# Optimization experiments

Measured on AMD Instinct MI355X. Metric: run time of the kernel, lower is better.

The kernel has to match this reference:

```python
"""Two-layer hybrid decoder trunk (YOCO-style dual path).

Layer 0: pre-RMSNorm -> single combined input projection [S5 input | SiLU gate] ->
  S5 complex-diagonal SSM (64 channel groups of 16, one 64-dim complex state per group,
  ZOH discretisation, associative scan over positions) -> GELU -> GLU -> * SiLU(gate) ->
  output projection -> residual; then gated per-layer input embedding.
Shared K/V: computed once from the residual stream after the last A layer (RMSNorm,
  key projection with per-head QK-norm, value projection).
Layer 1: pre-RMSNorm -> single combined projection [queries | SiLU gate] -> QK-norm ->
  causal differential attention (two softmax maps, learned lambda) with a T5 relative
  position bias table shared by all layers, swept in 128-query blocks -> per-head RMSNorm
  * (1 - lambda_init) -> * SiLU(gate) -> output projection -> residual; then gated
  per-layer input embedding.
Inputs: x (BATCH, SEQ, D_MODEL), p (DEPTH, BATCH, SEQ, 256), plus weights.
Output: (BATCH, SEQ, D_MODEL).
"""
import math
import jax, jax.numpy as jnp
from jax import lax

D_MODEL = 1024
BATCH = 8
SEQ = 4096
DEPTH = 2

N_A = DEPTH // 2
N_B = DEPTH - N_A
PLE_DIM = 256
SSM_WIDTH = D_MODEL
SSM_GROUP = 16
SSM_GROUPS = SSM_WIDTH // SSM_GROUP
SSM_STATE = 64
SSM_CHUNK = 128
DT_MIN = 0.001
DT_MAX = 0.1
HEAD_DIM = 64
V_DIM = 2 * HEAD_DIM
N_HEADS = D_MODEL // V_DIM
ATTN_WIDTH = N_HEADS * V_DIM
Q_BLOCK = 128
REL_BUCKETS = 32
REL_MAX_EXACT = REL_BUCKETS // 2
REL_MAX_DIST = 128
EPS = 1e-6
NEG_INF = -1e30


def rmsnorm(x, g=None):
    xf = x.astype(jnp.float32)
    y = xf * lax.rsqrt(jnp.mean(xf * xf, axis=-1, keepdims=True) + EPS)
    if g is not None:
        y = y * g.astype(jnp.float32)
    return y.astype(x.dtype)


def cmul(ar, ai, br, bi):
    return ar * br - ai * bi, ar * bi + ai * br


def s5_scan(u, lam_re, lam_im, log_dt, b_re, b_im, c_re, c_im, d):
    f32 = jnp.float32
    bsz, seq, _ = u.shape
    uf = u.astype(f32).reshape(bsz, seq, SSM_GROUPS, SSM_GROUP)
    dt = jnp.exp(log_dt.astype(f32))[:, None]
    lr, li = lam_re.astype(f32), lam_im.astype(f32)
    mag = jnp.exp(lr * dt)
    ab_re, ab_im = mag * jnp.cos(li * dt), mag * jnp.sin(li * dt)
    den = lr * lr + li * li
    nr, ni = ab_re - 1.0, ab_im
    f_re = (nr * lr + ni * li) / den
    f_im = (ni * lr - nr * li) / den
    bb_re, bb_im = cmul(f_re[..., None], f_im[..., None], b_re.astype(f32), b_im.astype(f32))
    cr, ci = c_re.astype(f32), c_im.astype(f32)
    n_chunks = seq // SSM_CHUNK
    u_chunks = uf.reshape(bsz, n_chunks, SSM_CHUNK, SSM_GROUPS, SSM_GROUP).transpose(1, 0, 2, 3, 4)
    a_shape = (bsz, SSM_CHUNK, SSM_GROUPS, SSM_STATE)
    a_re = jnp.broadcast_to(ab_re, a_shape)
    a_im = jnp.broadcast_to(ab_im, a_shape)

    def combine(e1, e2):
        a1r, a1i, b1r, b1i = e1
        a2r, a2i, b2r, b2i = e2
        ar, ai = cmul(a2r, a2i, a1r, a1i)
        br, bi = cmul(a2r, a2i, b1r, b1i)
        return ar, ai, br + b2r, bi + b2i

    def chunk_step(carry, uc):
        h_re, h_im = carry
        bu_re = jnp.einsum('btgc,gpc->btgp', uc, bb_re)
        bu_im = jnp.einsum('btgc,gpc->btgp', uc, bb_im)
        pr, pi, sr, si = lax.associative_scan(combine, (a_re, a_im, bu_re, bu_im), axis=1)
        hr, hi = cmul(pr, pi, h_re[:, None], h_im[:, None])
        sr, si = sr + hr, si + hi
        y = jnp.einsum('btgp,gcp->btgc', sr, cr) - jnp.einsum('btgp,gcp->btgc', si, ci)
        return (sr[:, -1], si[:, -1]), y

    init = (jnp.zeros((bsz, SSM_GROUPS, SSM_STATE), f32), jnp.zeros((bsz, SSM_GROUPS, SSM_STATE), f32))
    _, ys = lax.scan(chunk_step, init, u_chunks)
    y = ys.transpose(1, 0, 2, 3, 4).reshape(bsz, seq, SSM_WIDTH)
    y = y + d.astype(f32) * uf.reshape(bsz, seq, SSM_WIDTH)
    return y.astype(u.dtype)


def ssm_layer(x, norm_g, w_in, lam_re, lam_im, log_dt, b_re, b_im, c_re, c_im, d, w_glu, w_out):
    h = rmsnorm(x, norm_g)
    u, z = jnp.split(h @ w_in, 2, axis=-1)
    y = jax.nn.gelu(s5_scan(u, lam_re, lam_im, log_dt, b_re, b_im, c_re, c_im, d))
    ga, gb = jnp.split(y @ w_glu, 2, axis=-1)
    y = ga * jax.nn.sigmoid(gb)
    return (y * jax.nn.silu(z)) @ w_out


def shared_kv(x, kv_norm_g, w_k, w_v, k_norm_g):
    bsz, seq, _ = x.shape
    h = rmsnorm(x, kv_norm_g)
    k = rmsnorm((h @ w_k).reshape(bsz, seq, N_HEADS, 2, HEAD_DIM), k_norm_g)
    v = (h @ w_v).reshape(bsz, seq, N_HEADS, V_DIM)
    return k, v


def rel_bucket(rel):
    n = jnp.maximum(rel, 0)
    nf = jnp.maximum(n, 1).astype(jnp.float32)
    large = REL_MAX_EXACT + (jnp.log(nf / REL_MAX_EXACT) / math.log(REL_MAX_DIST / REL_MAX_EXACT)
                             * (REL_BUCKETS - REL_MAX_EXACT)).astype(jnp.int32)
    large = jnp.minimum(large, REL_BUCKETS - 1)
    return jnp.where(n < REL_MAX_EXACT, n, large)


def diff_attn_layer(x, k, v, rel_bias, layer_idx, norm_g, w_in, q_norm_g,
                    lam_q1, lam_k1, lam_q2, lam_k2, subln_g, w_out):
    f32 = jnp.float32
    bsz, seq, _ = x.shape
    h = rmsnorm(x, norm_g)
    q, z = jnp.split(h @ w_in, 2, axis=-1)
    q = rmsnorm(q.reshape(bsz, seq, N_HEADS, 2, HEAD_DIM), q_norm_g)
    lam_init = 0.8 - 0.6 * math.exp(-0.3 * layer_idx)
    lam = (jnp.exp(jnp.sum(lam_q1.astype(f32) * lam_k1.astype(f32)))
           - jnp.exp(jnp.sum(lam_q2.astype(f32) * lam_k2.astype(f32))) + lam_init)
    n_blocks = seq // Q_BLOCK
    qb = q.reshape(bsz, n_blocks, Q_BLOCK, N_HEADS, 2, HEAD_DIM).transpose(1, 0, 2, 3, 4, 5)
    k_pos = jnp.arange(seq, dtype=jnp.int32)
    scale = HEAD_DIM ** -0.5
    table = rel_bias.astype(f32)

    def block(args):
        q_blk, blk = args
        q_pos = blk * Q_BLOCK + jnp.arange(Q_BLOCK, dtype=jnp.int32)
        rel = q_pos[:, None] - k_pos[None, :]
        bias = table[rel_bucket(rel)].transpose(2, 0, 1)
        s = jnp.einsum('bqhcd,bkhcd->bchqk', q_blk, k, preferred_element_type=f32) * scale + bias
        s = jnp.where(rel >= 0, s, NEG_INF)
        pm = jax.nn.softmax(s, axis=-1)
        attn = pm[:, 0] - lam * pm[:, 1]
        return jnp.einsum('bhqk,bkhe->bqhe', attn.astype(v.dtype), v)

    o = lax.map(block, (qb, jnp.arange(n_blocks, dtype=jnp.int32)))
    o = o.transpose(1, 0, 2, 3, 4).reshape(bsz, seq, N_HEADS, V_DIM)
    o = (rmsnorm(o, subln_g) * (1.0 - lam_init)).reshape(bsz, seq, ATTN_WIDTH)
    return (o * jax.nn.silu(z)) @ w_out


def per_layer_embed(x, p_i, w_proj, w_gate):
    return x + jax.nn.sigmoid(rmsnorm(x) @ w_gate) * (p_i @ w_proj)


def setup_inputs(seed: int = 0) -> dict:
    key = jax.random.key(seed)
    ks = iter(jax.random.split(key, 40))

    def nrm(shape, std):
        return jax.random.normal(next(ks), shape, jnp.float32) * std

    def gain(shape):
        return 1.0 + nrm(shape, 0.02)

    E, G, P, C = SSM_WIDTH, SSM_GROUPS, SSM_STATE, SSM_GROUP
    inp = {}
    inp['x'] = nrm((BATCH, SEQ, D_MODEL), 1.0)
    inp['p'] = nrm((DEPTH, BATCH, SEQ, PLE_DIM), 1.0)
    inp['a_norm_g'] = gain((N_A, D_MODEL))
    inp['a_w_in'] = nrm((N_A, D_MODEL, 2 * E), D_MODEL ** -0.5)
    inp['a_lam_re'] = -0.5 + nrm((N_A, G, P), 0.01)
    inp['a_lam_im'] = jnp.float32(math.pi) * jnp.arange(P, dtype=jnp.float32) + nrm((N_A, G, P), 0.01)
    inp['a_log_dt'] = jax.random.uniform(next(ks), (N_A, G), jnp.float32, math.log(DT_MIN), math.log(DT_MAX))
    inp['a_b_re'] = nrm((N_A, G, P, C), (2 * C) ** -0.5)
    inp['a_b_im'] = nrm((N_A, G, P, C), (2 * C) ** -0.5)
    inp['a_c_re'] = nrm((N_A, G, C, P), 0.5)
    inp['a_c_im'] = nrm((N_A, G, C, P), 0.5)
    inp['a_d'] = nrm((N_A, E), 1.0)
    inp['a_w_glu'] = nrm((N_A, E, 2 * E), E ** -0.5)
    inp['a_w_out'] = nrm((N_A, E, D_MODEL), E ** -0.5)
    inp['kv_norm_g'] = gain((D_MODEL,))
    inp['w_k'] = nrm((D_MODEL, N_HEADS * 2 * HEAD_DIM), D_MODEL ** -0.5)
    inp['w_v'] = nrm((D_MODEL, N_HEADS * V_DIM), D_MODEL ** -0.5)
    inp['k_norm_g'] = gain((HEAD_DIM,))
    inp['b_norm_g'] = gain((N_B, D_MODEL))
    inp['b_w_in'] = nrm((N_B, D_MODEL, N_HEADS * 2 * HEAD_DIM + ATTN_WIDTH), D_MODEL ** -0.5)
    inp['b_q_norm_g'] = gain((N_B, HEAD_DIM))
    inp['b_lam_q1'] = nrm((N_B, HEAD_DIM), 0.1)
    inp['b_lam_k1'] = nrm((N_B, HEAD_DIM), 0.1)
    inp['b_lam_q2'] = nrm((N_B, HEAD_DIM), 0.1)
    inp['b_lam_k2'] = nrm((N_B, HEAD_DIM), 0.1)
    inp['b_subln_g'] = gain((N_B, V_DIM))
    inp['b_w_out'] = nrm((N_B, ATTN_WIDTH, D_MODEL), ATTN_WIDTH ** -0.5)
    inp['rel_bias'] = nrm((REL_BUCKETS, N_HEADS), 0.5)
    inp['ple_w_proj'] = nrm((DEPTH, PLE_DIM, D_MODEL), 0.5 * PLE_DIM ** -0.5)
    inp['ple_w_gate'] = nrm((DEPTH, D_MODEL, D_MODEL), D_MODEL ** -0.5)
    return inp


def reference(x, p, a_norm_g, a_w_in, a_lam_re, a_lam_im, a_log_dt, a_b_re, a_b_im,
              a_c_re, a_c_im, a_d, a_w_glu, a_w_out, kv_norm_g, w_k, w_v, k_norm_g,
              b_norm_g, b_w_in, b_q_norm_g, b_lam_q1, b_lam_k1, b_lam_q2, b_lam_k2,
              b_subln_g, b_w_out, rel_bias, ple_w_proj, ple_w_gate):
    k = v = None
    for i in range(DEPTH):
        if i < N_A:
            j = i
            x = x + ssm_layer(x, a_norm_g[j], a_w_in[j], a_lam_re[j], a_lam_im[j], a_log_dt[j],
                              a_b_re[j], a_b_im[j], a_c_re[j], a_c_im[j], a_d[j], a_w_glu[j], a_w_out[j])
        else:
            if i == N_A:
                k, v = shared_kv(x, kv_norm_g, w_k, w_v, k_norm_g)
            j = i - N_A
            x = x + diff_attn_layer(x, k, v, rel_bias, i, b_norm_g[j], b_w_in[j], b_q_norm_g[j],
                                    b_lam_q1[j], b_lam_k1[j], b_lam_q2[j], b_lam_k2[j],
                                    b_subln_g[j], b_w_out[j])
        x = per_layer_embed(x, p[i], ple_w_proj[i], ple_w_gate[i])
    return x
```

## Files before the change

### kernel.hip

```cpp
#include <hip/hip_runtime.h>
#include <hip/hip_cooperative_groups.h>
#include <cstdio>
#include <cstdint>
#include <cmath>
namespace cg = cooperative_groups;

#ifndef MK_N_LAUNCHES
#define MK_N_LAUNCHES 1
#endif

#ifndef PROBE_MASK
#define PROBE_MASK 0
#endif

#define LAS __attribute__((address_space(3)))
typedef unsigned short bf16_t;
typedef short bf16x8 __attribute__((ext_vector_type(8)));
typedef short s16x4 __attribute__((ext_vector_type(4)));
typedef float f32x2 __attribute__((ext_vector_type(2)));
typedef float f32x4 __attribute__((ext_vector_type(4)));
typedef float f32x16 __attribute__((ext_vector_type(16)));
typedef unsigned u32x2 __attribute__((ext_vector_type(2)));
typedef unsigned u32x4 __attribute__((ext_vector_type(4)));
typedef __bf16 bf16x2_t __attribute__((ext_vector_type(2)));
// ... 723 lines not shown
        glds16(nk + (long)nt1 * 8192, (unsigned)__builtin_amdgcn_readfirstlane(kdst + 2 * SLOTB)); glds16(nk + (long)nt1 * 8192 + 512, (unsigned)__builtin_amdgcn_readfirstlane(kdst + 2 * SLOTB + 1024));
        const bf16_t* Qn = P.q + ((long)(nbh >> 3) * SEQ + nqb * 128 + wq * 32 + r32) * DM + (nbh & 7) * 128 + cmap * 64 + hi * 8;
#pragma unroll
        for (int d0 = 0; d0 < 4; ++d0) qr[d0] = *(const bf16x8*)(Qn + d0 * 16);
    }
    LAS float* ex = (LAS float*)(shm + LDS_EX) + wq * 4096;
    {
        LAS float* exs = ex + cmap * 2048;
#pragma unroll
        for (int e2 = 0; e2 < 2; ++e2)
#pragma unroll
            for (int r = 0; r < 16; ++r) exs[(e2 * 16 + r) * 64 + lane] = (cmap ? o[e2][r] : o[2 + e2][r]) * rl[r];
    }
    asm volatile("s_waitcnt lgkmcnt(0)\n\ts_barrier" ::: "memory");
    float vk[2][16], ssq[16];
    {   const LAS float* exr = ex + (cmap ^ 1) * 2048;
#pragma unroll
        for (int r = 0; r < 16; ++r) ssq[r] = 0.f;
#pragma unroll
        for (int e2 = 0; e2 < 2; ++e2)
#pragma unroll
            for (int r = 0; r < 16; ++r) { const float mine = (cmap ? o[2 + e2][r] : o[e2][r]) * rl[r], oth = exr[(e2 * 16 + r) * 64 + lane];
                const float v = cmap ? oth - mine : mine - oth; vk[e2][r] = v; ssq[r] += v * v; }
    }
#pragma unroll
    for (int r = 0; r < 16; ++r) ssq[r] = rowsum32(ssq[r]);
    if (r32 == 0) {
#pragma unroll
        for (int r = 0; r < 16; ++r) wsf[hi * 16 + r] = ssq[r];
    }
    asm volatile("s_waitcnt lgkmcnt(0)\n\ts_barrier" ::: "memory");
    { const LAS float* wsp = (const LAS float*)(shm + LDS_WSF) + (wid ^ 4) * 64 + hi * 16;
#pragma unroll
      for (int r = 0; r < 16; ++r) ssq[r] = rsqrtf((ssq[r] + wsp[r]) * (1.0f / 128.0f) + EPS) * (1.0f - LAM_INIT); }
#pragma unroll
    for (int e2 = 0; e2 < 2; ++e2) { const float gsub = P.subln[cmap * 64 + e2 * 32 + r32];
#pragma unroll
        for (int r = 0; r < 16; ++r) ex[crow(r, hi) * 128 + cmap * 64 + e2 * 32 + r32] = vk[e2][r] * ssq[r] * gsub; }
    asm volatile("s_waitcnt lgkmcnt(0)" ::: "memory");
#pragma unroll
    for (int i = 0; i < 4; ++i) { const int pc = lane + 64 * i; const LAS f32x4* sp = (const LAS f32x4*)(ex + (pc >> 3) * 128 + cmap * 64 + (pc & 7) * 8);
        f32x4 z0, z1; unpack8(zq[i], z0, z1);
        *(u32x4*)(P.og + gbase + (size_t)(pc >> 3) * DM + (pc & 7) * 8) = pack8(sp[0] * z0, sp[1] * z1); }
}
#undef SBAR
#undef WAIT_BAR

__device__ __forceinline__ void unit_of(int U, int vcu, int G, int& bh, int& qb) {
    if (G == 256) {
        const int k = U >> 8, x = vcu >> 5, c = vcu & 31; bh = x * 8 + k;
        qb = (k & 1) ? 31 - ((c + 4 * (k - 1)) & 31) : ((c + 4 * k) & 31);
    } else { bh = U >> 5; qb = U & 31; }
}
__device__ __forceinline__ void attn_tables(const Params& P, LAS unsigned char* shm) {
    LAS float* misc = (LAS float*)(shm + LDS_MISC);
    if (threadIdx.x < 64) {
        const int l = threadIdx.x;
        const float s1 = wave_sum(P.lq1[l] * P.lk1[l]), s2 = wave_sum(P.lq2[l] * P.lk2[l]);
        if (l == 0) misc[0] = expf(s1) - expf(s2) + LAM_INIT;
    }
    for (int e = threadIdx.x; e < 8 * 129; e += 512) { const int hh = e / 129, i = e - hh * 129, n = i - 1;
        ((LAS float*)(shm + LDS_BT))[hh * BT_STRIDE + i] = (i == 0) ? -INFINITY : (P.rel_bias[t5_bucket(n) * NH + hh] - P.rel_bias[31 * NH + hh]) * LOG2E; }
}
__device__ __forceinline__ void attn_phase(const Params& P, LAS unsigned char* shm, int vcu, int G, bool tables_ready) {
    LAS float* misc = (LAS float*)(shm + LDS_MISC);
    if (!tables_ready) {
    if (threadIdx.x < 64) {
        const int l = threadIdx.x;
        const float s1 = wave_sum(P.lq1[l] * P.lk1[l]), s2 = wave_sum(P.lq2[l] * P.lk2[l]);
        if (l == 0) misc[0] = expf(s1) - expf(s2) + LAM_INIT;
    }
    for (int e = threadIdx.x; e < 8 * 129; e += 512) { const int hh = e / 129, i = e - hh * 129, n = i - 1;
        ((LAS float*)(shm + LDS_BT))[hh * BT_STRIDE + i] = (i == 0) ? -INFINITY : (P.rel_bias[t5_bucket(n) * NH + hh] - P.rel_bias[31 * NH + hh]) * LOG2E; }
    }
    __syncthreads();
    const float lam = misc[0];
    bool first = true; bf16x8 qr[4];
#pragma unroll
    for (int d0 = 0; d0 < 4; ++d0) qr[d0] = bf16x8{};
    if (__builtin_amdgcn_readfirstlane((int)(threadIdx.x >> 6)) >= 4) __builtin_amdgcn_s_setprio(1);
    for (int U = vcu; U < 2048; U += G) {
        int bh, qb, nbh = 0, nqb = 0; unit_of(U, vcu, G, bh, qb);
        const bool has_next = (U + G < 2048); if (has_next) unit_of(U + G, vcu, G, nbh, nqb);
        attn_unit(P, bh, qb, shm, lam, first, has_next, nbh, nqb, qr); first = false;
    }
    __builtin_amdgcn_s_setprio(0);
}
}

struct Args { const float* in[30]; float* out; unsigned char* ws; int ph_lo, ph_hi; };

constexpr int LDS_BYTES = 147456;

__device__ __forceinline__ void transpose_item(const float* W, int ldsrc, int scol0, const float* gain, bf16_t* WT, int K, int nrow0, int k0, LAS float* scr, int lane) {
    float wv[32];
#pragma unroll
    for (int i = 0; i < 32; ++i) wv[i] = W[(size_t)(k0 + 2 * i + (lane >> 5)) * ldsrc + scol0 + (lane & 31)];
#pragma unroll
    for (int i = 0; i < 32; ++i) { const int kk = 2 * i + (lane >> 5); float v = wv[i]; if (gain) v *= gain[k0 + kk]; scr[kk * 33 + (lane & 31)] = v; }
    asm volatile("s_waitcnt lgkmcnt(0)" ::: "memory");
    const int c = lane & 7;
#pragma unroll
    for (int j = 0; j < 4; ++j) { const int n = (lane >> 3) + 8 * j; const LAS float* s = scr + (8 * c) * 33 + n;
        u32x4 o; o.x = cvtpk(s[0 * 33], s[1 * 33]); o.y = cvtpk(s[2 * 33], s[3 * 33]); o.z = cvtpk(s[4 * 33], s[5 * 33]); o.w = cvtpk(s[6 * 33], s[7 * 33]);
        *(u32x4*)(WT + (size_t)(nrow0 + n) * K + k0 + 8 * c) = o; }
    asm volatile("s_waitcnt lgkmcnt(0)" ::: "memory");
}
__device__ __forceinline__ void cpow(float lr, float li, float dt, float n, float& re, float& im) { const float mag = __expf(lr * dt * n), ang = li * dt * n; re = mag * __cosf(ang); im = mag * __sinf(ang); }
__device__ __forceinline__ void zoh_f(float lr, float li, float dt, float& fr_, float& fi_) {
    const float x = lr * dt, y = li * dt, ex = __expf(x), sh = __sinf(0.5f * y);
    const float nr = expm1f(x) * __cosf(y) - 2.0f * sh * sh, ni = ex * __sinf(y), den = lr * lr + li * li;
    fr_ = (nr * lr + ni * li) / den; fi_ = (ni * lr - nr * li) / den;
}

__device__ __forceinline__ void prologue(const Args& a, LAS unsigned char* lds, int vcu, int G) {
    const int tid = threadIdx.x, lane = tid & 63, wave = __builtin_amdgcn_readfirstlane(tid >> 6);
    const int gw = vcu * 8 + wave, NGW = G * 8;
    unsigned char* ws = a.ws;
    const float *lam_re = a.in[4], *lam_im = a.in[5], *log_dt = a.in[6], *b_re = a.in[7], *b_im = a.in[8], *c_re = a.in[9], *c_im = a.in[10], *dvec = a.in[11];
    bf16_t* bts = (bf16_t*)(ws + WS_BTS); bf16_t* w1s = (bf16_t*)(ws + WS_W1S);
    constexpr int N_D3 = NG * TC, N_D1 = NG * TC, N_D2 = NG * TC, N_D4 = NG * TC, N_D5 = 64, TG = TC * GC, N_X = M / 8;
    constexpr int T_IN0 = 16 * 64, T_GLU = 16 * 64, T_SQ = 16 * 32, T_PRJ = 4 * 32, T_QKV = 16 * 128;
    constexpr int N_T = T_IN0 + T_GLU + 4 * T_SQ + 2 * T_PRJ + T_QKV;
    constexpr int O_D1 = N_D3, O_D2 = O_D1 + N_D1, O_D4 = O_D2 + N_D2, O_D5 = O_D4 + N_D4, O_T = O_D5 + N_D5, O_X = O_T + N_T, N_ALL = O_X + N_X;
    LAS float* scr = (LAS float*)(lds + wave * 16384);
    static_assert(N_ALL == 229 * 64, "item blocks");
    for (int it0 = gw; it0 < N_ALL; it0 += NGW) {
// ... 48 lines not shown
            *(u32x4*)di = (u32x4){cvtpk(vi[0], vi[1]), cvtpk(vi[2], vi[3]), cvtpk(vi[4], vi[5]), cvtpk(vi[6], vi[7])};
            *(u32x4*)(di + 8) = (u32x4){cvtpk(vi[8], vi[9]), cvtpk(vi[10], vi[11]), cvtpk(vi[12], vi[13]), cvtpk(vi[14], vi[15])};
        } else if (it < O_D4) {
            const int r = it - O_D2, g = r / TC, t = r % TC, p = lane; const float dt = __expf(log_dt[g]);
            const float lr = lam_re[g * NP + p], li = lam_im[g * NP + p];
            float ar, ai; cpow(lr, li, dt, (float)(t + 1), ar, ai);
            float crv[GC], civ[GC];
#pragma unroll
            for (int c = 0; c < GC; ++c) { crv[c] = c_re[(g * GC + c) * NP + p]; civ[c] = c_im[(g * GC + c) * NP + p]; }
#pragma unroll
            for (int c = 0; c < GC; ++c) { const float cr = crv[c], ci = civ[c];
                bf16_t* d = bts + ((size_t)g * TG + t * GC + c) * KX; d[p] = f2bf(cr * ar - ci * ai); d[64 + p] = f2bf(-(cr * ai + ci * ar)); }
        } else if (it < O_D5) {
            const int r = it - O_D4, g = r / TC, t = r % TC; const int npc = (TC - 1 - t) * 2;
            for (int idx = lane; idx < GC * npc; idx += 64) { const int c = idx / npc, pc = idx - c * npc;
                *(u32x4*)(bts + ((size_t)g * TG + t * GC + c) * KX + 128 + (t + 1) * GC + pc * 8) = (u32x4){0u, 0u, 0u, 0u}; }
        } else if (it < O_T) {
            const int g = it - O_D5, p = lane; float ar, ai; cpow(lam_re[g * NP + p], lam_im[g * NP + p], __expf(log_dt[g]), (float)TC, ar, ai);
            float* at = (float*)(ws + WS_AT); at[(g * NP + p) * 2] = ar; at[(g * NP + p) * 2 + 1] = ai;
        } else if (it < O_X) {
            int r = it - O_T;
            if (r < T_IN0) { const int kb = r >> 6, nb = r & 63; transpose_item(a.in[3], 2048, 32 * nb, a.in[2], (bf16_t*)(ws + WS_W_IN0), 1024, 32 * nb, 64 * kb, scr, lane); continue; } r -= T_IN0;
            if (r < T_GLU) { const int kb = r >> 6, nb = r & 63, n0 = 32 * nb; transpose_item(a.in[12], 2048, ((n0 >> 7) & 1) * 1024 + 128 * (n0 >> 8) + (n0 & 127), nullptr, (bf16_t*)(ws + WS_W_GLU), 1024, n0, 64 * kb, scr, lane); continue; } r -= T_GLU;
            if (r < T_SQ) { transpose_item(a.in[13], 1024, 32 * (r & 31), nullptr, (bf16_t*)(ws + WS_W_OUT0), 1024, 32 * (r & 31), 64 * (r >> 5), scr, lane); continue; } r -= T_SQ;
            if (r < T_SQ) { transpose_item(a.in[29], 1024, 32 * (r & 31), nullptr, (bf16_t*)(ws + WS_W_GATE0), 1024, 32 * (r & 31), 64 * (r >> 5), scr, lane); continue; } r -= T_SQ;
            if (r < T_SQ) { transpose_item(a.in[26], 1024, 32 * (r & 31), nullptr, (bf16_t*)(ws + WS_W_OUT1), 1024, 32 * (r & 31), 64 * (r >> 5), scr, lane); continue; } r -= T_SQ;
            if (r < T_SQ) { transpose_item(a.in[29] + (size_t)DM * DM, 1024, 32 * (r & 31), nullptr, (bf16_t*)(ws + WS_W_GATE1), 1024, 32 * (r & 31), 64 * (r >> 5), scr, lane); continue; } r -= T_SQ;
            if (r < T_PRJ) { transpose_item(a.in[28], 1024, 32 * (r & 31), nullptr, (bf16_t*)(ws + WS_W_PROJ0), 256, 32 * (r & 31), 64 * (r >> 5), scr, lane); continue; } r -= T_PRJ;
            if (r < T_PRJ) { transpose_item(a.in[28] + (size_t)PLE * DM, 1024, 32 * (r & 31), nullptr, (bf16_t*)(ws + WS_W_PROJ1), 256, 32 * (r & 31), 64 * (r >> 5), scr, lane); continue; } r -= T_PRJ;
            { const int kb = r >> 7, nb = r & 127, n0 = 32 * nb, type = n0 >> 10, within = n0 & 1023;
              const int scol = 256 * (within >> 8) + 64 * ((within >> 5) & 3) + 32 * ((within >> 7) & 1);
              const float* src = type == 0 ? a.in[15] : (type == 1 ? a.in[16] : a.in[19]); const int ld = type < 2 ? 1024 : 2048;
              const float* gain = type < 2 ? a.in[14] : a.in[18];
              transpose_item(src, ld, scol + (type == 3 ? 1024 : 0), gain, (bf16_t*)(ws + WS_W_QKV), 1024, n0, 64 * kb, scr, lane); }
        } else {
            const int r0 = (it - O_X) * 8; float* ss0 = (float*)(ws + WS_SS0); bf16_t* xb = (bf16_t*)(ws + WS_XB);
            f32x4 v[8][2][2];
#pragma unroll
            for (int rr = 0; rr < 8; ++rr)
#pragma unroll
                for (int j = 0; j < 2; ++j) { const f32x4* xr = (const f32x4*)(a.in[0] + (size_t)(r0 + rr) * DM + (lane + 64 * j) * 8);
                    v[rr][j][0] = __builtin_nontemporal_load(xr); v[rr][j][1] = __builtin_nontemporal_load(xr + 1); }
#pragma unroll
            for (int rr = 0; rr < 8; ++rr) { const int row = r0 + rr; float s = 0.f;
#pragma unroll
                for (int j = 0; j < 2; ++j) { s += sumsq4(v[rr][j][0]) + sumsq4(v[rr][j][1]); *(u32x4*)(xb + (size_t)row * DM + (lane + 64 * j) * 8) = pack8(v[rr][j][0], v[rr][j][1]); }
                s = wave_sum(s); if (lane == 0) ss0[row] = s; }
        }
    }
}

__device__ __forceinline__ void convert_p(const float* p, bf16_t* pb, int layer, bool xl, int XI, int KR, int vcu, int G) {
    const int lane = threadIdx.x & 63, wave = __builtin_amdgcn_readfirstlane(threadIdx.x >> 6);
    const int first = xl ? XI * 256 + KR * 8 + wave : vcu * 8 + wave, step = xl ? 2048 : G * 8, lim = xl ? XI * 256 + 256 : 2048;
    for (int it = first; it < lim; it += step) {
        const size_t e0 = (size_t)layer * M * PLE + (size_t)it * 4096; const float* sp = p + e0; bf16_t* dp = pb + e0;
        f32x4 v[8][2];
#pragma unroll
        for (int j = 0; j < 8; ++j) { const f32x4* q = (const f32x4*)(sp + (lane + 64 * j) * 8); v[j][0] = __builtin_nontemporal_load(q); v[j][1] = __builtin_nontemporal_load(q + 1); }
#pragma unroll
        for (int j = 0; j < 8; ++j) *(u32x4*)(dp + (lane + 64 * j) * 8) = pack8(v[j][0], v[j][1]);
    }
}

__device__ __forceinline__ void ssm_state_phase(const bf16_t* aext, const bf16_t* w1s, float* S, int vcu, int G) {
    const int lane = threadIdx.x & 63, r32 = lane & 31, hi = lane >> 5, w = __builtin_amdgcn_readfirstlane(threadIdx.x >> 6);
    for (int unit = vcu; unit < 512; unit += G) {
        const int g = unit >> 3, cb = (unit & 7) * 256 + w * 32;
        const bf16_t* arow = aext + ((size_t)(g * NCHUNK + cb + r32)) * KX + 128 + 8 * hi;
        const bf16_t* brow = w1s + ((size_t)g * 128 + r32) * (TC * GC) + 8 * hi;
        f32x16 acc[4];
#pragma unroll
        for (int n = 0; n < 4; ++n) acc[n] = f32x16{};
#pragma unroll 8
        for (int kk = 0; kk < TC * GC / 16; ++kk) {
            const bf16x8 av = *(const bf16x8*)(arow + 16 * kk);
#pragma unroll
            for (int n = 0; n < 4; ++n) { const bf16x8 bv = *(const bf16x8*)(brow + (size_t)n * 32 * (TC * GC) + 16 * kk); acc[n] = __builtin_amdgcn_mfma_f32_32x32x16_bf16(av, bv, acc[n], 0, 0, 0); }
        }
#pragma unroll
        for (int n = 0; n < 4; ++n)
#pragma unroll
            for (int r = 0; r < 16; ++r) S[((size_t)(g * NCHUNK + cb + att::crow(r, hi))) * 128 + n * 32 + r32] = acc[n][r];
    }
}
__device__ __forceinline__ void ssm_scan_phase(const float* S, const float* at, bf16_t* aext, int vcu, int G) {
    const int tid = threadIdx.x;
    if (tid >= 128) return;
    for (int item = vcu; item < 256; item += G) {
        const int idx = item * 128 + tid, p = idx & 63, g = (idx >> 6) & 63, b = idx >> 12;
        const float ar = at[(g * NP + p) * 2], ai = at[(g * NP + p) * 2 + 1]; float hr = 0.f, hi_ = 0.f;
        const size_t base0 = (size_t)g * NCHUNK + (size_t)b * NCK;
        for (int ck0 = 0; ck0 < NCK; ck0 += 32) {
            float sr[32], si[32];
#pragma unroll
            for (int i = 0; i < 32; ++i) { sr[i] = S[(base0 + ck0 + i) * 128 + p]; si[i] = S[(base0 + ck0 + i) * 128 + 64 + p]; }
#pragma unroll
            for (int i = 0; i < 32; ++i) {
                aext[(base0 + ck0 + i) * KX + p] = f2bf(hr); aext[(base0 + ck0 + i) * KX + 64 + p] = f2bf(hi_);
                const float nr = ar * hr - ai * hi_ + sr[i], ni = ar * hi_ + ai * hr + si[i]; hr = nr; hi_ = ni;
            }
        }
    }
}


__device__ __forceinline__ void ssm_state_scan_fused(const bf16_t* aext_c, const bf16_t* w1s, const float* at, bf16_t* aext, LAS unsigned char* lds, int vcu, bool xl, int XI, int KR) {
// ... 25 lines not shown
#pragma unroll
            for (int n = 0; n < 4; ++n)
#pragma unroll
                for (int r = 0; r < 16; ++r) Sl[(w * 32 + att::crow(r, hi)) * 129 + n * 32 + r32] = acc[n][r];
        }
        __syncthreads();
        const int p = tid & 63, seg = __builtin_amdgcn_readfirstlane(tid >> 6);
        float ar = 0.f, ai = 0.f;
        LAS float* sp = Sl + (seg * 64) * 129 + p;
        if (tid < 256) {
            ar = at[(g * NP + p) * 2]; ai = at[(g * NP + p) * 2 + 1]; float hr = 0.f, hi_ = 0.f;
#pragma unroll 8
            for (int ck = 0; ck < 64; ++ck) { const float sr = sp[ck * 129], si = sp[ck * 129 + 64]; const float nr = ar * hr - ai * hi_ + sr, ni = ar * hi_ + ai * hr + si; hr = nr; hi_ = ni; }
            Eb[(seg * 64 + p) * 2] = hr; Eb[(seg * 64 + p) * 2 + 1] = hi_;
        }
        __syncthreads();
        if (tid < 256) {
            float qr = ar, qi = ai;
#pragma unroll
            for (int k = 0; k < 6; ++k) { const float nr = qr * qr - qi * qi, ni = 2.f * qr * qi; qr = nr; qi = ni; }
            float hr = 0.f, hi_ = 0.f;
            for (int sg = 0; sg < seg; ++sg) { const float er = Eb[(sg * 64 + p) * 2], ei = Eb[(sg * 64 + p) * 2 + 1]; const float nr = qr * hr - qi * hi_ + er, ni = qr * hi_ + qi * hr + ei; hr = nr; hi_ = ni; }
#pragma unroll 8
            for (int ck = 0; ck < 64; ++ck) {
                const float sr = sp[ck * 129], si = sp[ck * 129 + 64];
                ((LAS unsigned*)sp)[ck * 129] = (unsigned)f2bf(hr) | ((unsigned)f2bf(hi_) << 16);
                const float nr = ar * hr - ai * hi_ + sr, ni = ar * hi_ + ai * hr + si; hr = nr; hi_ = ni;
            }
        }
        __syncthreads();
        {
            for (int pc = tid; pc < 256 * 16; pc += 512) { const int row = pc >> 4, j = pc & 15, isim = j >> 3, p0 = (j & 7) * 8;
                const LAS unsigned* wp = (const LAS unsigned*)Sl + row * 129 + p0;
                unsigned v[8];
#pragma unroll
                for (int e = 0; e < 8; ++e) v[e] = isim ? (wp[e] >> 16) : (wp[e] & 0xffffu);
                u32x4 o; o.x = v[0] | (v[1] << 16); o.y = v[2] | (v[3] << 16); o.z = v[4] | (v[5] << 16); o.w = v[6] | (v[7] << 16);
                *(u32x4*)(aext + ((size_t)g * NCHUNK + cb0 + row) * KX + isim * 64 + p0) = o; }
            asm volatile("s_waitcnt vmcnt(0)" ::: "memory");
        }
        __syncthreads();
    }
}

#ifndef USE_CG_SYNC
#define USE_CG_SYNC 0
#endif
#define XB_TMO      128
#define XB_XCNT(j)  (256  + 64 * (j))
#define XB_XSUB(j)  (1280 + 64 * (j))
#define XB_XGEN(j)  (2304 + 64 * (j))
#define XB_TOP      3328
#define XB_TOPGEN   3392
#define XCD_BAR_WORDS 3456
#define XB_SPIN_CAP (1u << 20)
__device__ __forceinline__ unsigned xb_ld(unsigned* p)              { return __hip_atomic_load(p, __ATOMIC_RELAXED, __HIP_MEMORY_SCOPE_AGENT); }
__device__ __forceinline__ unsigned xb_add(unsigned* p, unsigned v) { return __hip_atomic_fetch_add(p, v, __ATOMIC_RELAXED, __HIP_MEMORY_SCOPE_AGENT); }
__device__ __forceinline__ unsigned xb_xcc_id() { return (unsigned)__builtin_amdgcn_s_getreg((3 << 11) | 20) & 0xFu; }
#define XB_SPIN(cond, bar) do { unsigned _sp = 0; while (cond) { __builtin_amdgcn_s_sleep(1); \
    if ((++_sp & 255u) == 0u) { if (xb_ld(&(bar)[XB_TMO])) break; if (_sp > XB_SPIN_CAP) { atomicAdd(&(bar)[XB_TMO], 1u); break; } } } } while (0)
struct XcdBarrier { unsigned* bar; unsigned x; volatile LAS unsigned* st; };
__device__ __forceinline__ XcdBarrier xcd_barrier_post(unsigned* bar, volatile LAS unsigned* st) {
    XcdBarrier b; b.bar = bar; b.x = xb_xcc_id(); b.st = st;
    if (threadIdx.x == 0) st[2] = xb_add(&bar[XB_XCNT(b.x)], 1u);
    return b;
}
__device__ __forceinline__ void xcd_barrier_complete(unsigned* bar, unsigned x, unsigned& nloc, unsigned& nx) {
    const unsigned G = gridDim.x * gridDim.y * gridDim.z;
    unsigned sum, cnt, mine, sp = 0u;
    for (;;) {
        sum = 0u; cnt = 0u; mine = 0u;
#pragma unroll
        for (unsigned j = 0; j < 16; ++j) { const unsigned c = xb_ld(&bar[XB_XCNT(j)]); sum += c; cnt += (c > 0u) ? 1u : 0u; mine = (j == x) ? c : mine; }
        if (sum == G) break;
        __builtin_amdgcn_s_sleep(1);
        if ((++sp & 255u) == 0u) { if (xb_ld(&bar[XB_TMO])) break; if (sp > XB_SPIN_CAP) { atomicAdd(&bar[XB_TMO], 1u); break; } }
    }
    nloc = mine > 0u ? mine : 1u; nx = cnt > 0u ? cnt : 1u;
}
__device__ __forceinline__ void xcd_census_shape(unsigned* bar, unsigned x, unsigned& xidx, unsigned& regular) {
    unsigned idx = 0u, npop = 0u, ok = 1u;
#pragma unroll
    for (unsigned j = 0; j < 16; ++j) { const unsigned c = xb_ld(&bar[XB_XCNT(j)]); if (c > 0u) { npop++; if (j < x) idx++; if (c != 32u) ok = 0u; } }
    xidx = idx; regular = (ok && npop == 8u) ? 1u : 0u;
}
__device__ __forceinline__ void xcd_barrier(const XcdBarrier& b, bool local_only = false) {
    asm volatile("s_waitcnt vmcnt(0)" ::: "memory");
    __syncthreads();
    if (threadIdx.x == 0) {
        unsigned* bar = b.bar;
        __builtin_amdgcn_s_waitcnt(0);
        unsigned nloc = b.st[0], nx = b.st[1];
        if (nloc == 0u) { xcd_barrier_complete(bar, b.x, nloc, nx); unsigned xi, rg; xcd_census_shape(bar, b.x, xi, rg); b.st[3] = xi; b.st[4] = rg; b.st[0] = nloc; b.st[1] = nx; }
        const unsigned old = xb_add(&bar[XB_XSUB(b.x)], 1u);
        const unsigned gen = old / nloc;
        if (old + 1u == (gen + 1u) * nloc) {
            if (!local_only) {
            __builtin_amdgcn_fence(__ATOMIC_RELEASE, "agent");
            asm volatile("s_waitcnt vmcnt(0)" ::: "memory");
            const unsigned og = xb_add(&bar[XB_TOP], 1u);
            const unsigned tg = og / nx;
            if (og + 1u == (tg + 1u) * nx) xb_add(&bar[XB_TOPGEN], 1u);
            else XB_SPIN(xb_ld(&bar[XB_TOPGEN]) == tg, bar);
            }
            __builtin_amdgcn_fence(__ATOMIC_ACQUIRE, "agent");
            xb_add(&bar[XB_XGEN(b.x)], 1u);
            asm volatile("s_waitcnt vmcnt(0)" ::: "memory");
        } else {
            XB_SPIN(xb_ld(&bar[XB_XGEN(b.x)]) == gen, bar);
            __builtin_amdgcn_fence(__ATOMIC_ACQUIRE, "agent");
            asm volatile("s_waitcnt vmcnt(0)" ::: "memory");
        }
    }
    __syncthreads();
}
__device__ __forceinline__ void xcd_barrier_local_arrive(const XcdBarrier& b) {
    asm volatile("s_waitcnt vmcnt(0)" ::: "memory");
    __syncthreads();
    if (threadIdx.x == 0) {
        unsigned* bar = b.bar;
        __builtin_amdgcn_s_waitcnt(0);
        const unsigned nloc = b.st[0];
        const unsigned old = xb_add(&bar[XB_XSUB(b.x)], 1u);
        const unsigned gen = old / nloc;
        if (old + 1u == (gen + 1u) * nloc) { xb_add(&bar[XB_XGEN(b.x)], 1u); b.st[5] = 0xffffffffu; }
        else b.st[5] = gen;
    }
}
__device__ __forceinline__ void xcd_barrier_local_wait(const XcdBarrier& b) {
    if (threadIdx.x == 0) {
        unsigned* bar = b.bar;
        const unsigned gen = b.st[5];
        if (gen != 0xffffffffu) XB_SPIN(xb_ld(&bar[XB_XGEN(b.x)]) == gen, bar);
        __builtin_amdgcn_fence(__ATOMIC_ACQUIRE, "agent");
        asm volatile("s_waitcnt vmcnt(0)" ::: "memory");
    }
    __syncthreads();
}
constexpr int LDS_XB_OFF = 140 * 1024;
constexpr size_t CTL_ZERO_BYTES = 65536;

__global__ void __launch_bounds__(512, 2) fwd_kernel(Args args) {
    extern __shared__ __attribute__((aligned(16))) unsigned char lds_raw[];
    LAS unsigned char* lds = (LAS unsigned char*)lds_raw;
    const int G = gridDim.x, bx = blockIdx.x;
    const int vcu = (G % 8 == 0) ? (bx % 8) * (G / 8) + bx / 8 : bx;
    unsigned char* ws = args.ws;
    const int lo = args.ph_lo, hi = args.ph_hi;
#define IN(k) (lo <= (k) && (k) < hi)
#if USE_CG_SYNC
#define SEAM(k) do { if (IN(k) && IN((k) + 1)) { cg::this_grid().sync(); } } while (0)
#else
    XcdBarrier bar; bar.bar = (unsigned*)ws + 1024; bar.x = 0; bar.st = nullptr;
    if (hi - lo > 1) {
        volatile LAS unsigned* st = (volatile LAS unsigned*)(lds + LDS_XB_OFF);
        if (threadIdx.x < 8) st[threadIdx.x] = 0u;
        __syncthreads();
        bar = xcd_barrier_post((unsigned*)ws + 1024, st);
    }
#define SEAM(k) do { if (IN(k) && IN((k) + 1)) { xcd_barrier(bar); } } while (0)
#endif
    float* xs = args.out;
    if (IN(0)) { prologue(args, lds, vcu, G); }
    SEAM(0);
#if !USE_CG_SYNC
    const bool xl = (hi - lo > 1) && lo == 0 && hi >= 12 && G == 256 && __builtin_amdgcn_readfirstlane((int)bar.st[4]) != 0;
    const int XI = xl ? __builtin_amdgcn_readfirstlane((int)bar.st[3]) : 0, KR = xl ? (__builtin_amdgcn_readfirstlane((int)bar.st[2]) & 31) : 0;
#define SEAMX(k) do { if (IN(k) && IN((k) + 1)) { xcd_barrier(bar, xl); } } while (0)
#else
    const bool xl = false; const int XI = 0, KR = 0;
#define SEAMX(k) SEAM(k)
#endif
    if (IN(1)) {
        { pg8::Gemm g{(const bf16_t*)(ws + WS_XB), (const bf16_t*)(ws + WS_W_IN0), DM, DM}; pg8::DualOrder S; S.init(M, 2048, DM, G, bx, xl, XI, KR);
          const LAS float* rl_ = nullptr; if (xl) { pg8::row_scales1_to_lds((const float*)(ws + WS_SS0), 16 * XI + (KR & 7), (LAS float*)(lds + pg8::LDS_RS_OFF)); rl_ = (const LAS float*)(lds + pg8::LDS_RS_OFF); }
          pg8::EpiInProj E{(const float*)(ws + WS_SS0), (bf16_t*)(ws + WS_AEXT), (bf16_t*)(ws + WS_SZ0), rl_};
          pg8::gemm_phase<pg8::EpiInProj, pg8::DualOrder, true>(lds, g, S, E); }
    }
    SEAMX(1);
    const bool ssm_fused = (G == 256) && IN(2) && IN(3) && IN(4);
    if (ssm_fused) ssm_state_scan_fused((const bf16_t*)(ws + WS_AEXT), (const bf16_t*)(ws + WS_W1S), (const float*)(ws + WS_AT), (bf16_t*)(ws + WS_AEXT), lds, vcu, xl, XI, KR);
    else {
    if (IN(2)) ssm_state_phase((const bf16_t*)(ws + WS_AEXT), (const bf16_t*)(ws + WS_W1S), (float*)(ws + WS_S), vcu, G);
    SEAM(2);
    if (IN(3)) ssm_scan_phase((const float*)(ws + WS_S), (const float*)(ws + WS_AT), (bf16_t*)(ws + WS_AEXT), vcu, G);
    SEAM(3);
    }
    if (IN(4)) { pg8::Gemm g{(const bf16_t*)(ws + WS_AEXT), (const bf16_t*)(ws + WS_BTS), KX, KX}; pg8::SsmOrder S{G, vcu, xl, XI, KR};
        pg8::EpiY E{(bf16_t*)(ws + WS_YB)}; pg8::gemm_phase<pg8::EpiY, pg8::SsmOrder, true>(lds, g, S, E); }
    if (xl && IN(4) && IN(5)) { xcd_barrier_local_arrive(bar); convert_p(args.in[1], (bf16_t*)(ws + WS_PB), 0, xl, XI, KR, vcu, G); xcd_barrier_local_wait(bar); }
    else { SEAMX(4); if (IN(5)) convert_p(args.in[1], (bf16_t*)(ws + WS_PB), 0, xl, XI, KR, vcu, G); }
    if (IN(5)) { pg8::Gemm g{(const bf16_t*)(ws + WS_YB), (const bf16_t*)(ws + WS_W_GLU), M, DM}; pg8::DualOrder S; S.init(M, 2048, DM, G, bx, xl, XI, KR);
        pg8::EpiGlu E{(const bf16_t*)(ws + WS_SZ0), (bf16_t*)(ws + WS_GB)}; pg8::gemm_phase<pg8::EpiGlu, pg8::DualOrder, true, 1>(lds, g, S, E); }
    SEAMX(5);
    const bool pflip = xl && (XI & 1);
    if (IN(6) && (pflip || !xl)) { pg8::Gemm g{(const bf16_t*)(ws + WS_PB), (const bf16_t*)(ws + WS_W_PROJ0), PLE, PLE}; pg8::DualOrder S; S.init(M, DM, PLE, G, bx, xl, XI, KR);
        pg8::EpiStore E{(bf16_t*)(ws + WS_PP0)}; pg8::gemm_phase<pg8::EpiStore, pg8::DualOrder, true>(lds, g, S, E); }
    if (IN(6)) { pg8::Gemm g{(const bf16_t*)(ws + WS_GB), (const bf16_t*)(ws + WS_W_OUT0), DM, DM}; pg8::DualOrder S; S.init(M, DM, DM, G, bx, xl, XI, KR);
        pg8::EpiOutRes<true, false> E{nullptr, (const bf16_t*)(ws + WS_XB), (bf16_t*)(ws + WS_X1B), (float*)(ws + WS_SSP1)}; pg8::gemm_phase<pg8::EpiOutRes<true, false>, pg8::DualOrder, true, 3>(lds, g, S, E); }
    if (IN(6) && xl && !pflip) { pg8::Gemm g{(const bf16_t*)(ws + WS_PB), (const bf16_t*)(ws + WS_W_PROJ0), PLE, PLE}; pg8::DualOrder S; S.init(M, DM, PLE, G, bx, xl, XI, KR);
        pg8::EpiStore E{(bf16_t*)(ws + WS_PP0)}; pg8::gemm_phase<pg8::EpiStore, pg8::DualOrder, true>(lds, g, S, E); }
    SEAMX(6);
    if (IN(7)) { pg8::Gemm g{(const bf16_t*)(ws + WS_X1B), (const bf16_t*)(ws + WS_W_GATE0), DM, DM}; pg8::DualOrder S; S.init(M, DM, DM, G, bx, xl, XI, KR);
        const LAS float* rl_ = nullptr; if (xl) { pg8::row_scales_to_lds((const float*)(ws + WS_SSP1), 16 * XI + (KR & 7), (LAS float*)(lds + pg8::LDS_RS_OFF)); rl_ = (const LAS float*)(lds + pg8::LDS_RS_OFF); }
        pg8::EpiGate<false> E{(const bf16_t*)(ws + WS_X1B), (const bf16_t*)(ws + WS_PP0), (const float*)(ws + WS_SSP1), (bf16_t*)(ws + WS_X2B), (float*)(ws + WS_SSP2), nullptr, rl_};
        pg8::gemm_phase<pg8::EpiGate<false>, pg8::DualOrder, true, 3>(lds, g, S, E); }
    SEAMX(7);
    if (IN(8)) { pg8::Gemm g{(const bf16_t*)(ws + WS_X2B), (const bf16_t*)(ws + WS_W_QKV), DM, DM}; pg8::DualOrder S; S.init(M, 4096, DM, G, bx, xl, XI, KR);
        const LAS float* rl_ = nullptr; if (xl) { pg8::row_scales_to_lds((const float*)(ws + WS_SSP2), 16 * XI + (KR & 7), (LAS float*)(lds + pg8::LDS_RS_OFF)); rl_ = (const LAS float*)(lds + pg8::LDS_RS_OFF); }
        pg8::EpiQKV E{(const float*)(ws + WS_SSP2), args.in[17], args.in[20], (bf16_t*)(ws + WS_K), (bf16_t*)(ws + WS_V), (bf16_t*)(ws + WS_Q), (bf16_t*)(ws + WS_SZ1), 0.125f * LOG2E, rl_};
        pg8::gemm_phase<pg8::EpiQKV, pg8::DualOrder, true, 3>(lds, g, S, E); }
    const att::Params AP{(const bf16_t*)(ws + WS_Q), (const bf16_t*)(ws + WS_K), (const bf16_t*)(ws + WS_V), (const bf16_t*)(ws + WS_SZ1), (bf16_t*)(ws + WS_OG),
                         args.in[27], args.in[20], args.in[17], args.in[21], args.in[22], args.in[23], args.in[24], args.in[25]};
    const bool attn_pre = xl && IN(8) && IN(9);
    if (attn_pre) { xcd_barrier_local_arrive(bar); convert_p(args.in[1], (bf16_t*)(ws + WS_PB), 1, xl, XI, KR, vcu, G); att2::attn_tables(AP, lds); xcd_barrier_local_wait(bar); }
    else { SEAMX(8); if (IN(9)) convert_p(args.in[1], (bf16_t*)(ws + WS_PB), 1, xl, XI, KR, vcu, G); }
    if (IN(9)) att2::attn_phase(AP, lds, xl ? XI * 32 + KR : vcu, G, attn_pre);
    SEAMX(9);
    if (IN(10) && (pflip || !xl)) { pg8::Gemm g{(const bf16_t*)(ws + WS_PB) + (size_t)M * PLE, (const bf16_t*)(ws + WS_W_PROJ1), PLE, PLE}; pg8::DualOrder S; S.init(M, DM, PLE, G, bx, xl, XI, KR);
        pg8::EpiStore E{(bf16_t*)(ws + WS_PP1)}; pg8::gemm_phase<pg8::EpiStore, pg8::DualOrder, true>(lds, g, S, E); }
    if (IN(10)) { pg8::Gemm g{(const bf16_t*)(ws + WS_OG), (const bf16_t*)(ws + WS_W_OUT1), DM, DM}; pg8::DualOrder S; S.init(M, DM, DM, G, bx, xl, XI, KR);
        pg8::EpiOutRes<true> E{nullptr, (const bf16_t*)(ws + WS_X2B), (bf16_t*)(ws + WS_X3B), (float*)(ws + WS_SSP3)}; pg8::gemm_phase<pg8::EpiOutRes<true>, pg8::DualOrder, true>(lds, g, S, E); }
    if (IN(10) && xl && !pflip) { pg8::Gemm g{(const bf16_t*)(ws + WS_PB) + (size_t)M * PLE, (const bf16_t*)(ws + WS_W_PROJ1), PLE, PLE}; pg8::DualOrder S; S.init(M, DM, PLE, G, bx, xl, XI, KR);
        pg8::EpiStore E{(bf16_t*)(ws + WS_PP1)}; pg8::gemm_phase<pg8::EpiStore, pg8::DualOrder, true>(lds, g, S, E); }
    SEAMX(10);
    if (IN(11)) { pg8::Gemm g{(const bf16_t*)(ws + WS_X3B), (const bf16_t*)(ws + WS_W_GATE1), DM, DM}; pg8::DualOrder S; S.init(M, DM, DM, G, bx, xl, XI, KR);
        const LAS float* rl_ = nullptr; if (xl) { pg8::row_scales_to_lds((const float*)(ws + WS_SSP3), 16 * XI + (KR & 7), (LAS float*)(lds + pg8::LDS_RS_OFF)); rl_ = (const LAS float*)(lds + pg8::LDS_RS_OFF); }
        pg8::EpiGate<true> E{(const bf16_t*)(ws + WS_X3B), (const bf16_t*)(ws + WS_PP1), (const float*)(ws + WS_SSP3), nullptr, nullptr, xs, rl_};
        pg8::gemm_phase<pg8::EpiGate<true>, pg8::DualOrder, true, 3>(lds, g, S, E); }
#undef SEAMX
#undef IN
#undef SEAM
}

extern "C" void kernel_launch(void* const* d_in, const int* in_sizes, int n_in, void* d_out, int out_size, void* d_ws, size_t ws_size, hipStream_t stream) {
    static int grid = 0;
    if (grid == 0) {
        if (n_in != 30 || in_sizes[0] != M * DM || out_size != M * DM || ws_size < WS_END) { fprintf(stderr, "kernel_launch: unexpected shapes (n_in %d, in0 %d, out %d, ws %zu)\n", n_in, n_in > 0 ? in_sizes[0] : -1, out_size, ws_size); grid = -1; return; }
        int dev = 0, cus = 0, per_cu = 0;
        if (hipGetDevice(&dev) != hipSuccess || hipDeviceGetAttribute(&cus, hipDeviceAttributeMultiprocessorCount, dev) != hipSuccess) { grid = -1; return; }
        if (hipFuncSetAttribute((const void*)fwd_kernel, hipFuncAttributeMaxDynamicSharedMemorySize, LDS_BYTES) != hipSuccess) { fprintf(stderr, "kernel_launch: hipFuncSetAttribute failed\n"); grid = -1; return; }
        if (hipOccupancyMaxActiveBlocksPerMultiprocessor(&per_cu, (const void*)fwd_kernel, 512, LDS_BYTES) != hipSuccess || per_cu < 1) { fprintf(stderr, "kernel_launch: occupancy query failed (%d)\n", per_cu); (void)hipGetLastError(); grid = -1; return; }
        grid = cus * 1;
        fprintf(stderr, "kernel_launch: grid %d (cus %d, per_cu %d)\n", grid, cus, per_cu);
    }
    if (grid < 0) return;
    Args a{};
    for (int i = 0; i < 30; ++i) a.in[i] = (const float*)d_in[i];
    a.out = (float*)d_out; a.ws = (unsigned char*)d_ws;
#if MK_N_LAUNCHES == 1
    a.ph_lo = 0; a.ph_hi = 12;
#if !USE_CG_SYNC
    if (hipMemsetAsync(d_ws, 0, CTL_ZERO_BYTES, stream) != hipSuccess) { fprintf(stderr, "kernel_launch: hipMemsetAsync failed\n"); return; }
#endif
    void* kargs[] = {&a};
    hipError_t e = hipLaunchCooperativeKernel((const void*)fwd_kernel, dim3(grid), dim3(512), kargs, LDS_BYTES, stream);
    if (e != hipSuccess) fprintf(stderr, "kernel_launch: cooperative launch failed: %s (grid %d)\n", hipGetErrorString(e), grid);
#else
    for (int ph = 0; ph < 12; ++ph) { a.ph_lo = ph; a.ph_hi = ph + 1;
        for (int rep = 0; rep < 1 + ((PROBE_MASK >> ph) & 1); ++rep) hipLaunchKernelGGL(fwd_kernel, dim3(grid), dim3(512), LDS_BYTES, stream, a); }
#endif
}
```

Before: 1.317 ms.

## Replace XCD-wide barriers with 4-CU row-group barriers at GEMM seams

Adds a group barrier in which only the 4 CUs sharing a row-block group within an XCD synchronise, via per-group atomic counters. It replaces the full XCD barriers at seams 5, 6, 7 and 10, where the following phase reads only rows produced by the same group. The per-layer input conversion is remapped so each group converts exactly the rows it later consumes. The attention table setup is moved back inside the attention phase instead of overlapping it with the local barrier. The aim is less barrier wait and skew between phases, at the risk of correctness if any cross-group dependency was missed.

After: 1.312 ms. Within noise of the previous version (-0.4%).

```diff
diff --git a/kernel.hip b/kernel.hip
--- a/kernel.hip
+++ b/kernel.hip
@@ -799,7 +799,7 @@
         qb = (k & 1) ? 31 - ((c + 4 * (k - 1)) & 31) : ((c + 4 * k) & 31);
     } else { bh = U >> 5; qb = U & 31; }
 }
-__device__ __forceinline__ void attn_tables(const Params& P, LAS unsigned char* shm) {
+__device__ __forceinline__ void attn_phase(const Params& P, LAS unsigned char* shm, int vcu, int G) {
     LAS float* misc = (LAS float*)(shm + LDS_MISC);
     if (threadIdx.x < 64) {
         const int l = threadIdx.x;
@@ -808,18 +808,6 @@
     }
     for (int e = threadIdx.x; e < 8 * 129; e += 512) { const int hh = e / 129, i = e - hh * 129, n = i - 1;
         ((LAS float*)(shm + LDS_BT))[hh * BT_STRIDE + i] = (i == 0) ? -INFINITY : (P.rel_bias[t5_bucket(n) * NH + hh] - P.rel_bias[31 * NH + hh]) * LOG2E; }
-}
-__device__ __forceinline__ void attn_phase(const Params& P, LAS unsigned char* shm, int vcu, int G, bool tables_ready) {
-    LAS float* misc = (LAS float*)(shm + LDS_MISC);
-    if (!tables_ready) {
-    if (threadIdx.x < 64) {
-        const int l = threadIdx.x;
-        const float s1 = wave_sum(P.lq1[l] * P.lk1[l]), s2 = wave_sum(P.lq2[l] * P.lk2[l]);
-        if (l == 0) misc[0] = expf(s1) - expf(s2) + LAM_INIT;
-    }
-    for (int e = threadIdx.x; e < 8 * 129; e += 512) { const int hh = e / 129, i = e - hh * 129, n = i - 1;
-        ((LAS float*)(shm + LDS_BT))[hh * BT_STRIDE + i] = (i == 0) ? -INFINITY : (P.rel_bias[t5_bucket(n) * NH + hh] - P.rel_bias[31 * NH + hh]) * LOG2E; }
-    }
     __syncthreads();
     const float lam = misc[0];
     bool first = true; bf16x8 qr[4];
@@ -974,7 +962,7 @@
 
 __device__ __forceinline__ void convert_p(const float* p, bf16_t* pb, int layer, bool xl, int XI, int KR, int vcu, int G) {
     const int lane = threadIdx.x & 63, wave = __builtin_amdgcn_readfirstlane(threadIdx.x >> 6);
-    const int first = xl ? XI * 256 + KR * 8 + wave : vcu * 8 + wave, step = xl ? 2048 : G * 8, lim = xl ? XI * 256 + 256 : 2048;
+    const int first = xl ? (16 * XI + (KR & 7) + 8 * (wave >> 2)) * 16 + (KR >> 3) * 4 + (wave & 3) : vcu * 8 + wave, step = xl ? 2048 : G * 8, lim = 2048;
     for (int it = first; it < lim; it += step) {
         const size_t e0 = (size_t)layer * M * PLE + (size_t)it * 4096; const float* sp = p + e0; bf16_t* dp = pb + e0;
         f32x4 v[8][2];
@@ -1106,7 +1094,8 @@
 #define XB_XGEN(j)  (2304 + 64 * (j))
 #define XB_TOP      3328
 #define XB_TOPGEN   3392
-#define XCD_BAR_WORDS 3456
+#define XB_GCNT(j, g) (3520 + 64 * (j) + (g))
+#define XCD_BAR_WORDS 4544
 #define XB_SPIN_CAP (1u << 20)
 __device__ __forceinline__ unsigned xb_ld(unsigned* p)              { return __hip_atomic_load(p, __ATOMIC_RELAXED, __HIP_MEMORY_SCOPE_AGENT); }
 __device__ __forceinline__ unsigned xb_add(unsigned* p, unsigned v) { return __hip_atomic_fetch_add(p, v, __ATOMIC_RELAXED, __HIP_MEMORY_SCOPE_AGENT); }
@@ -1191,6 +1180,20 @@
     }
     __syncthreads();
 }
+__device__ __forceinline__ void grp_barrier(const XcdBarrier& b, int g) {
+    asm volatile("s_waitcnt vmcnt(0)" ::: "memory");
+    __syncthreads();
+    if (threadIdx.x == 0) {
+        unsigned* c = &b.bar[XB_GCNT(b.x, g)];
+        __builtin_amdgcn_s_waitcnt(0);
+        const unsigned old = xb_add(c, 1u);
+        const unsigned target = (old / 4u + 1u) * 4u;
+        XB_SPIN(xb_ld(c) < target, b.bar);
+        __builtin_amdgcn_fence(__ATOMIC_ACQUIRE, "agent");
+        asm volatile("s_waitcnt vmcnt(0)" ::: "memory");
+    }
+    __syncthreads();
+}
 constexpr int LDS_XB_OFF = 140 * 1024;
 constexpr size_t CTL_ZERO_BYTES = 65536;
 
@@ -1221,9 +1224,11 @@
     const bool xl = (hi - lo > 1) && lo == 0 && hi >= 12 && G == 256 && __builtin_amdgcn_readfirstlane((int)bar.st[4]) != 0;
     const int XI = xl ? __builtin_amdgcn_readfirstlane((int)bar.st[3]) : 0, KR = xl ? (__builtin_amdgcn_readfirstlane((int)bar.st[2]) & 31) : 0;
 #define SEAMX(k) do { if (IN(k) && IN((k) + 1)) { xcd_barrier(bar, xl); } } while (0)
+#define SEAMG(k) do { if (IN(k) && IN((k) + 1)) { if (xl) grp_barrier(bar, KR & 7); else xcd_barrier(bar); } } while (0)
 #else
     const bool xl = false; const int XI = 0, KR = 0;
 #define SEAMX(k) SEAM(k)
+#define SEAMG(k) SEAM(k)
 #endif
     if (IN(1)) {
         { pg8::Gemm g{(const bf16_t*)(ws + WS_XB), (const bf16_t*)(ws + WS_W_IN0), DM, DM}; pg8::DualOrder S; S.init(M, 2048, DM, G, bx, xl, XI, KR);
@@ -1246,7 +1251,7 @@
     else { SEAMX(4); if (IN(5)) convert_p(args.in[1], (bf16_t*)(ws + WS_PB), 0, xl, XI, KR, vcu, G); }
     if (IN(5)) { pg8::Gemm g{(const bf16_t*)(ws + WS_YB), (const bf16_t*)(ws + WS_W_GLU), M, DM}; pg8::DualOrder S; S.init(M, 2048, DM, G, bx, xl, XI, KR);
         pg8::EpiGlu E{(const bf16_t*)(ws + WS_SZ0), (bf16_t*)(ws + WS_GB)}; pg8::gemm_phase<pg8::EpiGlu, pg8::DualOrder, true, 1>(lds, g, S, E); }
-    SEAMX(5);
+    SEAMG(5);
     const bool pflip = xl && (XI & 1);
     if (IN(6) && (pflip || !xl)) { pg8::Gemm g{(const bf16_t*)(ws + WS_PB), (const bf16_t*)(ws + WS_W_PROJ0), PLE, PLE}; pg8::DualOrder S; S.init(M, DM, PLE, G, bx, xl, XI, KR);
         pg8::EpiStore E{(bf16_t*)(ws + WS_PP0)}; pg8::gemm_phase<pg8::EpiStore, pg8::DualOrder, true>(lds, g, S, E); }
@@ -1254,22 +1259,21 @@
         pg8::EpiOutRes<true, false> E{nullptr, (const bf16_t*)(ws + WS_XB), (bf16_t*)(ws + WS_X1B), (float*)(ws + WS_SSP1)}; pg8::gemm_phase<pg8::EpiOutRes<true, false>, pg8::DualOrder, true, 3>(lds, g, S, E); }
     if (IN(6) && xl && !pflip) { pg8::Gemm g{(const bf16_t*)(ws + WS_PB), (const bf16_t*)(ws + WS_W_PROJ0), PLE, PLE}; pg8::DualOrder S; S.init(M, DM, PLE, G, bx, xl, XI, KR);
         pg8::EpiStore E{(bf16_t*)(ws + WS_PP0)}; pg8::gemm_phase<pg8::EpiStore, pg8::DualOrder, true>(lds, g, S, E); }
-    SEAMX(6);
+    SEAMG(6);
     if (IN(7)) { pg8::Gemm g{(const bf16_t*)(ws + WS_X1B), (const bf16_t*)(ws + WS_W_GATE0), DM, DM}; pg8::DualOrder S; S.init(M, DM, DM, G, bx, xl, XI, KR);
         const LAS float* rl_ = nullptr; if (xl) { pg8::row_scales_to_lds((const float*)(ws + WS_SSP1), 16 * XI + (KR & 7), (LAS float*)(lds + pg8::LDS_RS_OFF)); rl_ = (const LAS float*)(lds + pg8::LDS_RS_OFF); }
         pg8::EpiGate<false> E{(const bf16_t*)(ws + WS_X1B), (const bf16_t*)(ws + WS_PP0), (const float*)(ws + WS_SSP1), (bf16_t*)(ws + WS_X2B), (float*)(ws + WS_SSP2), nullptr, rl_};
         pg8::gemm_phase<pg8::EpiGate<false>, pg8::DualOrder, true, 3>(lds, g, S, E); }
-    SEAMX(7);
+    SEAMG(7);
     if (IN(8)) { pg8::Gemm g{(const bf16_t*)(ws + WS_X2B), (const bf16_t*)(ws + WS_W_QKV), DM, DM}; pg8::DualOrder S; S.init(M, 4096, DM, G, bx, xl, XI, KR);
         const LAS float* rl_ = nullptr; if (xl) { pg8::row_scales_to_lds((const float*)(ws + WS_SSP2), 16 * XI + (KR & 7), (LAS float*)(lds + pg8::LDS_RS_OFF)); rl_ = (const LAS float*)(lds + pg8::LDS_RS_OFF); }
         pg8::EpiQKV E{(const float*)(ws + WS_SSP2), args.in[17], args.in[20], (bf16_t*)(ws + WS_K), (bf16_t*)(ws + WS_V), (bf16_t*)(ws + WS_Q), (bf16_t*)(ws + WS_SZ1), 0.125f * LOG2E, rl_};
         pg8::gemm_phase<pg8::EpiQKV, pg8::DualOrder, true, 3>(lds, g, S, E); }
-    const att::Params AP{(const bf16_t*)(ws + WS_Q), (const bf16_t*)(ws + WS_K), (const bf16_t*)(ws + WS_V), (const bf16_t*)(ws + WS_SZ1), (bf16_t*)(ws + WS_OG),
-                         args.in[27], args.in[20], args.in[17], args.in[21], args.in[22], args.in[23], args.in[24], args.in[25]};
-    const bool attn_pre = xl && IN(8) && IN(9);
-    if (attn_pre) { xcd_barrier_local_arrive(bar); convert_p(args.in[1], (bf16_t*)(ws + WS_PB), 1, xl, XI, KR, vcu, G); att2::attn_tables(AP, lds); xcd_barrier_local_wait(bar); }
+    if (xl && IN(8) && IN(9)) { xcd_barrier_local_arrive(bar); convert_p(args.in[1], (bf16_t*)(ws + WS_PB), 1, xl, XI, KR, vcu, G); xcd_barrier_local_wait(bar); }
     else { SEAMX(8); if (IN(9)) convert_p(args.in[1], (bf16_t*)(ws + WS_PB), 1, xl, XI, KR, vcu, G); }
-    if (IN(9)) att2::attn_phase(AP, lds, xl ? XI * 32 + KR : vcu, G, attn_pre);
+    if (IN(9)) { att::Params P{(const bf16_t*)(ws + WS_Q), (const bf16_t*)(ws + WS_K), (const bf16_t*)(ws + WS_V), (const bf16_t*)(ws + WS_SZ1), (bf16_t*)(ws + WS_OG),
+                               args.in[27], args.in[20], args.in[17], args.in[21], args.in[22], args.in[23], args.in[24], args.in[25]};
+        att2::attn_phase(P, lds, xl ? XI * 32 + KR : vcu, G); }
     SEAMX(9);
     if (IN(10) && (pflip || !xl)) { pg8::Gemm g{(const bf16_t*)(ws + WS_PB) + (size_t)M * PLE, (const bf16_t*)(ws + WS_W_PROJ1), PLE, PLE}; pg8::DualOrder S; S.init(M, DM, PLE, G, bx, xl, XI, KR);
         pg8::EpiStore E{(bf16_t*)(ws + WS_PP1)}; pg8::gemm_phase<pg8::EpiStore, pg8::DualOrder, true>(lds, g, S, E); }
@@ -1277,12 +1281,13 @@
         pg8::EpiOutRes<true> E{nullptr, (const bf16_t*)(ws + WS_X2B), (bf16_t*)(ws + WS_X3B), (float*)(ws + WS_SSP3)}; pg8::gemm_phase<pg8::EpiOutRes<true>, pg8::DualOrder, true>(lds, g, S, E); }
     if (IN(10) && xl && !pflip) { pg8::Gemm g{(const bf16_t*)(ws + WS_PB) + (size_t)M * PLE, (const bf16_t*)(ws + WS_W_PROJ1), PLE, PLE}; pg8::DualOrder S; S.init(M, DM, PLE, G, bx, xl, XI, KR);
         pg8::EpiStore E{(bf16_t*)(ws + WS_PP1)}; pg8::gemm_phase<pg8::EpiStore, pg8::DualOrder, true>(lds, g, S, E); }
-    SEAMX(10);
+    SEAMG(10);
     if (IN(11)) { pg8::Gemm g{(const bf16_t*)(ws + WS_X3B), (const bf16_t*)(ws + WS_W_GATE1), DM, DM}; pg8::DualOrder S; S.init(M, DM, DM, G, bx, xl, XI, KR);
         const LAS float* rl_ = nullptr; if (xl) { pg8::row_scales_to_lds((const float*)(ws + WS_SSP3), 16 * XI + (KR & 7), (LAS float*)(lds + pg8::LDS_RS_OFF)); rl_ = (const LAS float*)(lds + pg8::LDS_RS_OFF); }
         pg8::EpiGate<true> E{(const bf16_t*)(ws + WS_X3B), (const bf16_t*)(ws + WS_PP1), (const float*)(ws + WS_SSP3), nullptr, nullptr, xs, rl_};
         pg8::gemm_phase<pg8::EpiGate<true>, pg8::DualOrder, true, 3>(lds, g, S, E); }
 #undef SEAMX
+#undef SEAMG
 #undef IN
 #undef SEAM
 }
```
